# Optimization experiments

Measured on AMD Instinct MI355X. Metric: run time of the kernel, lower is better.

The kernel has to match this reference:

```python
"""One inference step of a YOCO-style hybrid decoder trunk (DEPTH layers) serving two request groups.

Layers 0..N_A_LAYERS-1 : RMSNorm -> chunked spatial-gating token MLP (gMLP SGU, causal 128-chunks, 8 channel groups) -> residual;
                         RMSNorm -> SwiGLU FFN -> residual.
After the last A layer : one shared MLA key/value side from the residual stream: RMSNorm -> W_dkv -> [latent c (RMSNorm'd), rotary key k_rope].
Layers N_A_LAYERS..    : RMSNorm -> multi-head latent attention (own query side: W_dq, q-norm, W_uq, W_o; shared W_uk, W_uv, latent, k_rope)
                         -> residual; RMSNorm -> SwiGLU FFN -> residual.
Final RMSNorm.

Inputs:
  x_prompt        (BATCH, SEQ, D_MODEL)           new sequences, positions 0..SEQ-1
  x_sample        (DEC_BATCH, DEC_SEQ, D_MODEL)   new tokens at positions PAST_LEN..PAST_LEN+DEC_SEQ-1
  cache_kv_latent (N_PHYS_PAGES, PAGE_SIZE, KV_LORA_RANK)  paged shared MLA latent of the sample group's past
  cache_k_rope    (N_PHYS_PAGES, PAGE_SIZE, QK_ROPE_DIM)   paged shared rotary key of the sample group's past
  page_table      (DEC_BATCH, PAST_LEN // PAGE_SIZE) int32 logical -> physical page
  + weights.
Returns (y_prompt, y_sample, kv_latent_prompt, k_rope_prompt, kv_latent_sample, k_rope_sample, sgu_v_sample):
  y_prompt         (BATCH, SEQ, D_MODEL)
  y_sample         (DEC_BATCH, DEC_SEQ, D_MODEL)
  kv_latent_prompt (BATCH, SEQ, KV_LORA_RANK)       new latent rows (row format of cache_kv_latent)
  k_rope_prompt    (BATCH, SEQ, QK_ROPE_DIM)        new rotary-key rows (row format of cache_k_rope)
  kv_latent_sample (DEC_BATCH, DEC_SEQ, KV_LORA_RANK)
  k_rope_sample    (DEC_BATCH, DEC_SEQ, QK_ROPE_DIM)
  sgu_v_sample     (N_A_LAYERS, DEC_BATCH, DEC_SEQ, D_SGU)  v rows of the new, partially filled chunk per A layer
"""
import functools
import jax, jax.numpy as jnp
from jax import lax

D_MODEL = 1024
BATCH = 8
SEQ = 2048
DEPTH = 4
DEC_BATCH = 128
DEC_SEQ = 1
PAST_LEN = 8192
PAGE_SIZE = 128

N_A_LAYERS = DEPTH // 2
N_B_LAYERS = DEPTH - N_A_LAYERS
CHUNK = 128
D_SGU = 2 * D_MODEL
SGU_GROUPS = 8
SGU_GROUP_DIM = D_SGU // SGU_GROUPS
N_HEADS = 16
QK_NOPE_DIM = 128
QK_ROPE_DIM = 64
V_HEAD_DIM = 128
Q_LORA_RANK = 384
KV_LORA_RANK = 256
ROPE_THETA = 10000.0
D_FF = -(-8 * D_MODEL // (3 * 256)) * 256
ATTN_SCALE = (QK_NOPE_DIM + QK_ROPE_DIM) ** -0.5
EPS = 1e-6
Q_BLOCK = 128


def rmsnorm(x, g):
    xf = x.astype(jnp.float32)
    y = xf * lax.rsqrt(jnp.mean(xf * xf, axis=-1, keepdims=True) + EPS)
    return (y * g.astype(jnp.float32)).astype(x.dtype)


def rope(x, pos):
    inv = ROPE_THETA ** (-jnp.arange(0, QK_ROPE_DIM, 2, dtype=jnp.float32) / QK_ROPE_DIM)
    ang = pos[:, None] * inv[None, :]
    ang = ang.reshape((ang.shape[0],) + (1,) * (x.ndim - 3) + (ang.shape[1],))
    cos, sin = jnp.cos(ang), jnp.sin(ang)
    x1, x2 = jnp.split(x.astype(jnp.float32), 2, axis=-1)
    return jnp.concatenate([x1 * cos - x2 * sin, x2 * cos + x1 * sin], axis=-1).astype(x.dtype)


def swiglu(h, w_in, w_out):
    g, u = jnp.split(h @ w_in, 2, axis=-1)
    return (jax.nn.silu(g) * u) @ w_out


def chunk_sgu(h, w_in, v_norm, w_s, b_s, w_out):
    z = jax.nn.gelu(h @ w_in)
    u, v = jnp.split(z, 2, axis=-1)
    v = rmsnorm(v, v_norm)
    B, L, _ = v.shape
    Lp = -(-L // CHUNK) * CHUNK
    vp = jnp.pad(v, ((0, 0), (0, Lp - L), (0, 0)))
    vc = vp.reshape(B, Lp // CHUNK, CHUNK, SGU_GROUPS, SGU_GROUP_DIM)
    ws = w_s * jnp.tril(jnp.ones((CHUNK, CHUNK), dtype=w_s.dtype))
    mixed = jnp.einsum('gts,bcsgd->bctgd', ws, vc) + jnp.transpose(b_s)[:, :, None]
    mixed = mixed.reshape(B, Lp, D_SGU)[:, :L]
    return (u * mixed) @ w_out, v


def shared_kv(h, norm_g, w_dkv, lat_norm, pos):
    ckr = rmsnorm(h, norm_g) @ w_dkv
    c = rmsnorm(ckr[..., :KV_LORA_RANK], lat_norm)
    kr = rope(ckr[..., KV_LORA_RANK:], pos)
    return c, kr


def mla_query(hn, w_dq, q_norm, w_uq, w_uk, pos):
    B, L, _ = hn.shape
    cq = rmsnorm(hn @ w_dq, q_norm)
    q = (cq @ w_uq).reshape(B, L, N_HEADS, QK_NOPE_DIM + QK_ROPE_DIM)
    q_nope, q_rope = q[..., :QK_NOPE_DIM], q[..., QK_NOPE_DIM:]
    q_rope = rope(q_rope, pos)
    q_lat = jnp.einsum('blhd,chd->blhc', q_nope, w_uk)
    return q_lat, q_rope


def attend_prompt(q_lat, q_rope, c, kr):
    B, L = q_lat.shape[:2]
    qb = min(Q_BLOCK, L)
    nb = L // qb
    ql = q_lat.reshape(B, nb, qb, N_HEADS, KV_LORA_RANK).transpose(1, 0, 2, 3, 4)
    qr = q_rope.reshape(B, nb, qb, N_HEADS, QK_ROPE_DIM).transpose(1, 0, 2, 3, 4)
    kpos = jnp.arange(L)

    def block(args):
        i, qlb, qrb = args
        s = (jnp.einsum('bqhc,bkc->bhqk', qlb, c, preferred_element_type=jnp.float32)
             + jnp.einsum('bqhr,bkr->bhqk', qrb, kr, preferred_element_type=jnp.float32)) * ATTN_SCALE
        qpos = i * qb + jnp.arange(qb)
        s = jnp.where(kpos[None, :] <= qpos[:, None], s, -jnp.inf)
        p = jax.nn.softmax(s, axis=-1).astype(c.dtype)
        return jnp.einsum('bhqk,bkc->bqhc', p, c)

    o = lax.map(block, (jnp.arange(nb), ql, qr))
    return o.transpose(1, 0, 2, 3, 4).reshape(B, L, N_HEADS, KV_LORA_RANK)


def attend_sample(q_lat, q_rope, c_new, kr_new, c_past, kr_past):
    s_past = (jnp.einsum('bqhc,bkc->bhqk', q_lat, c_past, preferred_element_type=jnp.float32)
              + jnp.einsum('bqhr,bkr->bhqk', q_rope, kr_past, preferred_element_type=jnp.float32))
    s_new = (jnp.einsum('bqhc,bkc->bhqk', q_lat, c_new, preferred_element_type=jnp.float32)
             + jnp.einsum('bqhr,bkr->bhqk', q_rope, kr_new, preferred_element_type=jnp.float32))
    n = c_new.shape[1]
    s_new = jnp.where(jnp.tril(jnp.ones((n, n), dtype=bool)), s_new, -jnp.inf)
    s = jnp.concatenate([s_past, s_new], axis=-1) * ATTN_SCALE
    p = jax.nn.softmax(s, axis=-1).astype(c_new.dtype)
    P = c_past.shape[1]
    return (jnp.einsum('bhqk,bkc->bqhc', p[..., :P], c_past)
            + jnp.einsum('bhqk,bkc->bqhc', p[..., P:], c_new))


def trunk(x, pos, attend, norm_mix, sgu_w_in, sgu_v_norm, sgu_w_s, sgu_b_s, sgu_w_out,
          norm_ffn, ffn_w_in, ffn_w_out, kv_norm, w_dkv, kv_latent_norm, w_uk, w_uv,
          w_dq, q_norm, w_uq, w_o, final_norm):
    h = x
    v_rows = []
    c = kr = None
    for l in range(DEPTH):
        hn = rmsnorm(h, norm_mix[l])
        if l < N_A_LAYERS:
            a_out, v = chunk_sgu(hn, sgu_w_in[l], sgu_v_norm[l], sgu_w_s[l], sgu_b_s[l], sgu_w_out[l])
            h = h + a_out
            v_rows.append(v)
        else:
            j = l - N_A_LAYERS
            q_lat, q_rope = mla_query(hn, w_dq[j], q_norm[j], w_uq[j], w_uk, pos)
            o_lat = attend(q_lat, q_rope, c, kr)
            o = jnp.einsum('blhc,chv->blhv', o_lat, w_uv)
            h = h + o.reshape(o.shape[0], o.shape[1], N_HEADS * V_HEAD_DIM) @ w_o[j]
        h = h + swiglu(rmsnorm(h, norm_ffn[l]), ffn_w_in[l], ffn_w_out[l])
        if l == N_A_LAYERS - 1:
            c, kr = shared_kv(h, kv_norm, w_dkv, kv_latent_norm, pos)
    return rmsnorm(h, final_norm), c, kr, jnp.stack(v_rows)


def setup_inputs(seed: int = 0) -> dict:
    key = jax.random.key(seed)
    ks = jax.random.split(key, 26)
    f32 = jnp.float32

    def w(k, shape, fan_in):
        return jax.random.normal(k, shape, f32) * fan_in ** -0.5

    def gain(k, shape):
        return 1.0 + 0.05 * jax.random.normal(k, shape, f32)

    n_pages = PAST_LEN // PAGE_SIZE
    n_used = DEC_BATCH * n_pages
    n_phys = n_used + max(1, n_used // 4)
    perm = jax.random.permutation(ks[3], n_phys)[:n_used]
    page_table = perm.reshape(DEC_BATCH, n_pages).astype(jnp.int32)

    return {
        "x_prompt": jax.random.normal(ks[0], (BATCH, SEQ, D_MODEL), f32),
        "x_sample": jax.random.normal(ks[1], (DEC_BATCH, DEC_SEQ, D_MODEL), f32),
        "cache_kv_latent": jax.random.normal(ks[2], (n_phys, PAGE_SIZE, KV_LORA_RANK), f32),
        "cache_k_rope": jax.random.normal(ks[4], (n_phys, PAGE_SIZE, QK_ROPE_DIM), f32),
        "page_table": page_table,
        "norm_mix": gain(ks[5], (DEPTH, D_MODEL)),
        "sgu_w_in": w(ks[6], (N_A_LAYERS, D_MODEL, 2 * D_SGU), D_MODEL),
        "sgu_v_norm": gain(ks[7], (N_A_LAYERS, D_SGU)),
        "sgu_w_s": 0.5 * w(ks[8], (N_A_LAYERS, SGU_GROUPS, CHUNK, CHUNK), CHUNK),
        "sgu_b_s": 1.0 + 0.1 * jax.random.normal(ks[9], (N_A_LAYERS, SGU_GROUPS, CHUNK), f32),
        "sgu_w_out": w(ks[10], (N_A_LAYERS, D_SGU, D_MODEL), D_SGU),
        "norm_ffn": gain(ks[11], (DEPTH, D_MODEL)),
        "ffn_w_in": w(ks[12], (DEPTH, D_MODEL, 2 * D_FF), D_MODEL),
        "ffn_w_out": w(ks[13], (DEPTH, D_FF, D_MODEL), D_FF),
        "kv_norm": gain(ks[14], (D_MODEL,)),
        "w_dkv": w(ks[15], (D_MODEL, KV_LORA_RANK + QK_ROPE_DIM), D_MODEL),
        "kv_latent_norm": gain(ks[16], (KV_LORA_RANK,)),
        "w_uk": w(ks[17], (KV_LORA_RANK, N_HEADS, QK_NOPE_DIM), KV_LORA_RANK),
        "w_uv": w(ks[18], (KV_LORA_RANK, N_HEADS, V_HEAD_DIM), KV_LORA_RANK),
        "w_dq": w(ks[19], (N_B_LAYERS, D_MODEL, Q_LORA_RANK), D_MODEL),
        "q_norm": gain(ks[20], (N_B_LAYERS, Q_LORA_RANK)),
        "w_uq": w(ks[21], (N_B_LAYERS, Q_LORA_RANK, N_HEADS * (QK_NOPE_DIM + QK_ROPE_DIM)), Q_LORA_RANK),
        "w_o": w(ks[22], (N_B_LAYERS, N_HEADS * V_HEAD_DIM, D_MODEL), N_HEADS * V_HEAD_DIM),
        "final_norm": gain(ks[23], (D_MODEL,)),
    }


def reference(x_prompt, x_sample, cache_kv_latent, cache_k_rope, page_table,
              norm_mix, sgu_w_in, sgu_v_norm, sgu_w_s, sgu_b_s, sgu_w_out,
              norm_ffn, ffn_w_in, ffn_w_out, kv_norm, w_dkv, kv_latent_norm, w_uk, w_uv,
              w_dq, q_norm, w_uq, w_o, final_norm):
    params = (norm_mix, sgu_w_in, sgu_v_norm, sgu_w_s, sgu_b_s, sgu_w_out,
              norm_ffn, ffn_w_in, ffn_w_out, kv_norm, w_dkv, kv_latent_norm, w_uk, w_uv,
              w_dq, q_norm, w_uq, w_o, final_norm)

    pos_p = jnp.arange(x_prompt.shape[1], dtype=jnp.float32)
    y_prompt, kv_latent_prompt, k_rope_prompt, _ = trunk(x_prompt, pos_p, attend_prompt, *params)

    n_seq, n_pages = page_table.shape
    c_past = cache_kv_latent[page_table].reshape(n_seq, n_pages * PAGE_SIZE, KV_LORA_RANK)
    kr_past = cache_k_rope[page_table].reshape(n_seq, n_pages * PAGE_SIZE, QK_ROPE_DIM)
    pos_s = jnp.arange(x_sample.shape[1], dtype=jnp.float32) + PAST_LEN
    attend_s = functools.partial(attend_sample, c_past=c_past, kr_past=kr_past)
    y_sample, kv_latent_sample, k_rope_sample, sgu_v_sample = trunk(x_sample, pos_s, attend_s, *params)

    return (y_prompt, y_sample, kv_latent_prompt, k_rope_prompt, kv_latent_sample, k_rope_sample, sgu_v_sample)
```

## Files before the change

### kernel.hip

```cpp
#include <hip/hip_runtime.h>
#include <cstdio>
#include <cstdint>

#ifndef MK_LAUNCHES
#define MK_LAUNCHES 1
#endif

#define LAS __attribute__((address_space(3)))
typedef unsigned short bf16_t;
typedef short bf16x8 __attribute__((ext_vector_type(8)));
typedef short s16x4 __attribute__((ext_vector_type(4)));
typedef float f32x2 __attribute__((ext_vector_type(2)));
typedef float f32x4 __attribute__((ext_vector_type(4)));
typedef float f32x16 __attribute__((ext_vector_type(16)));
typedef unsigned u32x2 __attribute__((ext_vector_type(2)));
typedef unsigned u32x4 __attribute__((ext_vector_type(4)));

constexpr int D = 1024, MP = 16384, MS = 128, MT = MP + MS, NPAN = 65, MPAD = NPAN * 256;
constexpr int SEQ = 2048, DSGU = 2048, DFF = 2816, QLR = 384, NH = 16, KVC = 256, RD = 64, QKD = 320, NQ = NH * QKD;
constexpr int NPAGES = 64;
constexpr float EPS = 1e-6f;
constexpr float QSCALE = 0.10411754627697264f;
constexpr int LDS_BYTES = 153600;
constexpr int LDS_MISC = 152576;
// ... 90 lines not shown
    }
    nloc = mine > 0u ? mine : 1u; nx = cnt > 0u ? cnt : 1u;
}
__device__ __forceinline__ void xcd_barrier(const XcdBarrier& b) {
    asm volatile("s_waitcnt vmcnt(0)" ::: "memory");
    __syncthreads();
    if (threadIdx.x == 0) {
        unsigned* bar = b.bar;
        __builtin_amdgcn_s_waitcnt(0);
        unsigned nloc = b.st[0], nx = b.st[1];
        if (nloc == 0u) { xcd_barrier_complete(bar, b.x, nloc, nx); b.st[0] = nloc; b.st[1] = nx; }
        const unsigned old = xb_add(&bar[XB_XSUB(b.x)], 1u);
        const unsigned gen = old / nloc;
        if (old + 1u == (gen + 1u) * nloc) {
            __builtin_amdgcn_fence(__ATOMIC_RELEASE, "agent");
            asm volatile("s_waitcnt vmcnt(0)" ::: "memory");
            const unsigned og = xb_add(&bar[XB_TOP], 1u);
            const unsigned tg = og / nx;
            if (og + 1u == (tg + 1u) * nx) xb_add(&bar[XB_TOPGEN], 1u);
            else XB_SPIN(xb_ld(&bar[XB_TOPGEN]) == tg, bar);
            __builtin_amdgcn_fence(__ATOMIC_ACQUIRE, "agent");
            xb_add(&bar[XB_XGEN(b.x)], 1u);
            asm volatile("s_waitcnt vmcnt(0)" ::: "memory");
        } else {
            XB_SPIN(xb_ld(&bar[XB_XGEN(b.x)]) == gen, bar);
            __builtin_amdgcn_fence(__ATOMIC_ACQUIRE, "agent");
            asm volatile("s_waitcnt vmcnt(0)" ::: "memory");
        }
    }
    __syncthreads();
}

namespace pg8 {
constexpr int BM = 256, BK = 64, HALF = 128, HTB = HALF * BK * 2, STAGE_BYTES = 8 * HTB, NXCD = 8, WGM = 8, NPAN_ = 65;
__host__ __device__ __forceinline__ int lds_byte(int r, int c) { const int st = (r >> 4) * 2 + (c >> 5), rr = r & 15, cc = c & 31, ob = rr * 64 + cc * 2; return st * 1024 + (ob ^ (((ob >> 9) & 1) << 5)); }
__host__ __device__ __forceinline__ void stage_rc(int b, int& R, int& C) { const int st = b / 1024, sb = b % 1024, swz = sb ^ (((sb >> 9) & 1) << 5); R = (st >> 1) * 16 + swz / 64; C = (st & 1) * 32 + (swz % 64) / 2; }
__host__ __device__ __forceinline__ int perm32(int rho) { const int n = rho >> 4, i = rho & 15; return 8 * (i >> 2) + 4 * n + (i & 3); }

struct Unit { int pm, pn, kc; };
struct Gemm { const bf16_t* A; const bf16_t* Bt; int lda, ldb, K; };

struct OrderMN {
    int nM, nN, nwg, G, c;
    __device__ void init(int nM_, int nN_, int G_, int c_) { nM = nM_; nN = nN_; nwg = nM * nN; G = G_; c = c_; }
    __device__ bool next(int i, Unit& u) const {
        const long L = (long)i * G + c; if (L >= nwg) return false;
        int wgid = (int)L; { const int q = nwg / NXCD, r = nwg % NXCD, xcd = wgid % NXCD, off = wgid / NXCD; wgid = (xcd < r ? xcd * (q + 1) : r * (q + 1) + (xcd - r) * q) + off; }
        const int nig = WGM * nN, gid = wgid / nig, fm = gid * WGM, gsz = (nM - fm) < WGM ? (nM - fm) : WGM;
        u.pm = fm + ((wgid % nig) % gsz); u.pn = (wgid % nig) / gsz; u.kc = 0; return true;
    }
    __device__ __forceinline__ int ktiles(const Gemm& g, const Unit&) const { return g.K / BK; }
    __device__ __forceinline__ const char* aptr(const Gemm& g, const Unit& u) const { return (const char*)(g.A + (size_t)u.pm * BM * g.lda); }
    __device__ __forceinline__ const char* bptr(const Gemm& g, const Unit& u) const { return (const char*)(g.Bt + (size_t)u.pn * BM * g.ldb); }
};

template <class Epi, class Sched>
__device__ __forceinline__ void gemm_phase(LAS unsigned char* lds, const Gemm g, const Sched& S, const Epi& E, int wv) {
    const int tid = opaque_tid(wv), wid = __builtin_amdgcn_readfirstlane(tid >> 6), lane = tid & 63, wr = wid >> 2, wc = wid & 3, fr = lane & 15, fq = lane >> 4;
    unsigned voffA[2], voffB[2];
#pragma unroll
    for (int i = 0; i < 2; ++i) { int R, C; stage_rc(tid * 16 + i * 8192, R, C); const int Rb = Epi::PERM ? ((R & ~31) + perm32(R & 31)) : R;
        voffA[i] = (unsigned)(R * g.lda + C) * 2u; voffB[i] = (unsigned)(Rb * g.ldb + C) * 2u; }
    const size_t kstep = (size_t)(BK * 2);
    const size_t hsA = (size_t)HALF * g.lda * 2, hsB = (size_t)HALF * g.ldb * 2;
    const unsigned ldsw = (unsigned)wid * 1024u;
    const int aoff = lds_byte(wr * 64 + fr, fq * 8), boff = lds_byte(wc * 32 + fr, fq * 8);
#define PG8_SA(b, h) (((b) * 2 + (h)) * HTB)
// ... 572 lines not shown
    const bf16_t* Hb = c.wsp<bf16_t>(WS_HB); const float* ssp = c.wsp<float>(WS_SSP); const float* gn = c.in(23); const float* slab = c.wsp<float>(WS_SLAB);
    for (int row = c.bid * 8 + wave_; row < MT; row += c.G * 8) {
        f32x4 h[4]; float sq = 0.f;
#pragma unroll
        for (int i = 0; i < 4; ++i) { const int col = i * 256 + lane_ * 4; const u32x2 b = *(const u32x2*)(Hb + (size_t)row * D + col); h[i] = (f32x4){bf_lo(b.x), bf_hi(b.x), bf_lo(b.y), bf_hi(b.y)};
            if (row >= MP) { for (int k = 0; k < 11; ++k) h[i] += *(const f32x4*)(slab + ((size_t)k * MS + (row - MP)) * D + col); sq += rsum4(h[i]); } }
        if (row >= MP) {
#pragma unroll
            for (int o = 32; o >= 1; o >>= 1) sq += shfl_xor_l(sq, o, lane_);
        } else {
#pragma unroll
            for (int k = 0; k < 4; ++k) { const f32x4 pz = *(const f32x4*)(ssp + (size_t)row * 32 + 4 * k); sq += (pz[0] + pz[1]) + (pz[2] + pz[3]); } }
        const float rstd = rsqrtf(sq * (1.0f / D) + EPS);
        float* o = row < MP ? c.out + O_YP + (size_t)row * D : c.out + O_YS + (size_t)(row - MP) * D;
#pragma unroll
        for (int i = 0; i < 4; ++i) { const int col = i * 256 + lane_ * 4; *(f32x4*)(o + col) = h[i] * rstd * *(const f32x4*)(gn + col); } }
}

#define AT_BAR() do { asm volatile("s_waitcnt lgkmcnt(0)" ::: "memory"); __builtin_amdgcn_s_barrier(); asm volatile("" ::: "memory"); } while (0)

__device__ __forceinline__ int kswz(int row) { return (((row >> 1) & 1) << 2) | ((row >> 2) & 3); }
__device__ __forceinline__ int vswz(int row) { return ((row & 3) << 2) | ((row >> 2) & 3); }
constexpr int A3_KB = 24576, A3_VB = 16384, A3_V0 = 2 * A3_KB;
struct A3Src { unsigned koff[3]; unsigned krope; unsigned voff[2]; };
__device__ __forceinline__ void attn3_issue(LAS unsigned char* lds, const unsigned char* ws, const A3Src& a, int t, int buf, int w) {
#pragma unroll
    for (int i = 0; i < 3; ++i) { const unsigned off = a.koff[i] + (unsigned)t * (((a.krope >> i) & 1u) ? 64u * QKD * 2u : 64u * 128u * 2u);
        __builtin_amdgcn_global_load_lds((const unsigned*)(ws + off), (LAS unsigned*)(lds + buf * A3_KB + (i * 8 + w) * 1024), 16, 0, 0); }
#pragma unroll
    for (int i = 0; i < 2; ++i)
        __builtin_amdgcn_global_load_lds((const unsigned*)(ws + (a.voff[i] + (unsigned)t * (64u * 128u * 2u))), (LAS unsigned*)(lds + A3_V0 + buf * A3_VB + (i * 8 + w) * 1024), 16, 0, 0);
}
template <int BUF>
__device__ __forceinline__ void attn3_tile(LAS unsigned char* lds, const unsigned char* ws, const A3Src& a, int t, int tn, int qw0, int w, int lane,
                                           const bf16x8 (&Qf)[12], f32x16 (&O)[4], float& mref, float& lsum) {
    const int h = lane >> 5, qr = lane & 31, blk16 = (lane >> 4) & 1, q4 = (lane & 15) >> 2, p = lane & 3;
    asm volatile("s_waitcnt vmcnt(0)" ::: "memory");
    AT_BAR();
    if (tn >= 0) attn3_issue(lds, ws, a, tn, BUF ^ 1, w);
    LAS unsigned char* kbuf = lds + BUF * A3_KB; LAS unsigned char* vbuf = lds + A3_V0 + BUF * A3_VB;
    unsigned kl = qr * 384, kx = (h ^ kswz(qr)) * 16, vl = (4 * h + q4) * 256 + 8 * (p & 1), vx = (((2 * blk16 + (p >> 1)) ^ h ^ (q4 << 2))) * 16;
    asm volatile("" : "+v"(kl), "+v"(kx), "+v"(vl), "+v"(vx));
#define A3_LDK(blk, ks) (*(const LAS bf16x8*)(kbuf + (kl + (kx ^ (32u * ((ks) & 3)))) + 128 * ((ks) >> 2) + 32 * (blk) * 384))
#define A3_QKS(blk, S, CHUNK, ks) do { \
              if constexpr ((ks) + RD - 1 < 12) kf[((ks) + RD - 1) % RD] = A3_LDK(blk, (ks) + RD - 1); \
              S = __builtin_amdgcn_mfma_f32_32x32x16_bf16(kf[(ks) % RD], Qf[ks], S, 0, 0, 0); \
              CHUNK(ks); \
              __builtin_amdgcn_sched_barrier(0); } while (0)
#define A3_QK(blk, S, CHUNK, RD_) do { constexpr int RD = RD_; bf16x8 kf[RD]; \
          _Pragma("unroll") for (int r = 0; r < 16; ++r) S[r] = 0.f; \
          _Pragma("unroll") for (int i = 0; i < RD - 1; ++i) kf[i] = A3_LDK(blk, i); \
          __builtin_amdgcn_s_setprio(1); \
          A3_QKS(blk, S, CHUNK, 0); A3_QKS(blk, S, CHUNK, 1); A3_QKS(blk, S, CHUNK, 2); A3_QKS(blk, S, CHUNK, 3); A3_QKS(blk, S, CHUNK, 4); A3_QKS(blk, S, CHUNK, 5); \
          A3_QKS(blk, S, CHUNK, 6); A3_QKS(blk, S, CHUNK, 7); A3_QKS(blk, S, CHUNK, 8); A3_QKS(blk, S, CHUNK, 9); A3_QKS(blk, S, CHUNK, 10); A3_QKS(blk, S, CHUNK, 11); \
          __builtin_amdgcn_s_setprio(0); } while (0)
#define A3_NOCHUNK(ks) do { } while (0)
    const unsigned vb = (unsigned)(size_t)lds + vl + BUF * A3_VB;
#define A3_LDV(blk, dst, i) do { \
            asm volatile("ds_read_b64_tr_b16 %0, %1 offset:%2" : "=&v"(dst[0]) : "v"(vb + (vx ^ (unsigned)(64 * ((i) & 3)))), "n"(A3_V0 + (32 * (blk) + 16 * ((i) >> 2)) * 256)); \
            asm volatile("ds_read_b64_tr_b16 %0, %1 offset:%2" : "=&v"(dst[1]) : "v"(vb + (vx ^ (unsigned)(64 * ((i) & 3) + 32))), "n"(A3_V0 + (32 * (blk) + 16 * ((i) >> 2) + 8) * 256)); } while (0)
#define A3_PVS(blk, P, i) do { \
              if constexpr ((i) + VD - 1 < 8) A3_LDV(blk, vf[((i) + VD - 1) % VD], (i) + VD - 1); \
              asm volatile("s_waitcnt lgkmcnt(%2)" : "+v"(vf[(i) % VD][0]), "+v"(vf[(i) % VD][1]) : "n"((i) + VD - 1 < 8 ? 2 * (VD - 1) : 2 * (7 - (i)))); \
              { u32x4 t4; t4.x = vf[(i) % VD][0].x; t4.y = vf[(i) % VD][0].y; t4.z = vf[(i) % VD][1].x; t4.w = vf[(i) % VD][1].y; \
                O[(i) & 3] = __builtin_amdgcn_mfma_f32_32x32x16_bf16(__builtin_bit_cast(bf16x8, t4), P[(i) >> 2], O[(i) & 3], 0, 0, 0); } \
              __builtin_amdgcn_sched_barrier(0); } while (0)
#define A3_PV(blk, P) do { constexpr int VD = 4; u32x2 vf[VD][2]; \
          A3_LDV(blk, vf[0], 0); A3_LDV(blk, vf[1], 1); A3_LDV(blk, vf[2], 2); \
          __builtin_amdgcn_s_setprio(1); \
          A3_PVS(blk, P, 0); A3_PVS(blk, P, 1); A3_PVS(blk, P, 2); A3_PVS(blk, P, 3); A3_PVS(blk, P, 4); A3_PVS(blk, P, 5); A3_PVS(blk, P, 6); A3_PVS(blk, P, 7); \
          __builtin_amdgcn_s_setprio(0); } while (0)
#define A3_SM(S, P) do { float mx = S[0]; \
        _Pragma("unroll") for (int r = 1; r < 16; ++r) mx = fmaxf(mx, S[r]); \
        mx = fmaxf(mx, shfl_xor_l(mx, 32, lane)); \
        if (__any(mx > mref + 8.0f)) { const float mn = fmaxf(mref, mx), alpha = fast_exp2(mref - mn); \
            _Pragma("unroll") for (int cb = 0; cb < 4; ++cb) \
                _Pragma("unroll") for (int r = 0; r < 16; ++r) O[cb][r] *= alpha; \
            lsum *= alpha; mref = mn; } \
        { float ps = 0.f; unsigned pk[8]; \
          _Pragma("unroll") for (int r = 0; r < 16; r += 2) { const float p0 = fast_exp2(S[r] - mref), p1 = fast_exp2(S[r + 1] - mref); ps += p0 + p1; pk[r >> 1] = cvt_pk_bf16(p0, p1); } \
          lsum += ps; \
          _Pragma("unroll") for (int s2 = 0; s2 < 2; ++s2) { u32x4 t4; t4.x = pk[4 * s2]; t4.y = pk[4 * s2 + 1]; t4.z = pk[4 * s2 + 2]; t4.w = pk[4 * s2 + 3]; P[s2] = __builtin_bit_cast(bf16x8, t4); } } } while (0)
#define A3_BLOCK(blk) do { f32x16 S; bf16x8 P[2]; \
        A3_QK(blk, S, A3_NOCHUNK, 5); \
        if (64 * t + 32 * (blk) == qw0) {             \
            _Pragma("unroll") for (int r = 0; r < 16; ++r) { const int key = (r & 3) + 8 * (r >> 2) + 4 * h; if (key > qr) S[r] = -1e30f; } } \
        A3_SM(S, P); \
        A3_PV(blk, P); } while (0)
    if (64 * t <= qw0 + 31) {
        A3_BLOCK(0);
        if (64 * t + 32 <= qw0 + 31) A3_BLOCK(1);
    }
#undef A3_BLOCK
#undef A3_PVS
#undef A3_LDK
#undef A3_QK
#undef A3_QKS
#undef A3_NOCHUNK
#undef A3_LDV
#undef A3_PV
#undef A3_SM
}
template <int rev> __device__ __forceinline__ void attn3_item(const Ctx& c, int b, int head, int qblk) {
    PH_IDS;
    const bf16_t* QH = c.wsp<bf16_t>(WS_QH); bf16_t* OV = c.wsp<bf16_t>(WS_OV);
    LAS unsigned char* lds = c.lds; const int lane = lane_, w = wave_, h = lane >> 5, qr = lane & 31;
    const int qw0 = 256 * qblk + 32 * w, nt = 4 * (qblk + 1);
    static_assert(WS_END < (size_t)4 << 30, "32-bit workspace offsets");
    const unsigned kn0 = (unsigned)(WS_KN + (size_t)(b * NH + head) * SEQ * 128 * 2), vh0 = (unsigned)(WS_VH + (size_t)(b * NH + head) * SEQ * 128 * 2), kr0 = (unsigned)(WS_KVB + ((size_t)b * SEQ * QKD + KVC) * 2);
    A3Src a; a.krope = 0u;
#pragma unroll
    for (int i = 0; i < 3; ++i) { const int Gq = (i * 8 + w) * 64 + lane, r = Gq / 24, chp = Gq - r * 24, ch = chp ^ kswz(r);
        if (ch < 16) a.koff[i] = kn0 + (unsigned)(r * 128 + ch * 8) * 2u; else { a.koff[i] = kr0 + (unsigned)(r * QKD + (ch - 16) * 8) * 2u; a.krope |= 1u << i; } }
#pragma unroll
    for (int i = 0; i < 2; ++i) { const int Gq = (i * 8 + w) * 64 + lane, r = Gq >> 4, chp = Gq & 15, ch = chp ^ vswz(r); a.voff[i] = vh0 + (unsigned)(r * 128 + ch * 8) * 2u; }
    AT_BAR();
    constexpr int step = rev ? -1 : 1; int t = rev ? nt - 1 : 0;
    attn3_issue(lds, c.ws, a, t, 0, w);
    bf16x8 Qf[12];
    { const bf16_t* qrow = QH + ((size_t)b * SEQ + qw0 + qr) * 3072 + head * 192 + 8 * h;
#pragma unroll
      for (int ks = 0; ks < 12; ++ks) Qf[ks] = *(const bf16x8*)(qrow + 16 * ks); }
    f32x16 O[4];
#pragma unroll
    for (int cb = 0; cb < 4; ++cb)
#pragma unroll
        for (int r = 0; r < 16; ++r) O[cb][r] = 0.f;
    float mref = -1e30f, lsum = 0.f;
    for (int i = 0; i < nt; i += 2, t += 2 * step) {
        attn3_tile<0>(lds, c.ws, a, t, t + step, qw0, w, lane, Qf, O, mref, lsum);
        attn3_tile<1>(lds, c.ws, a, t + step, i + 2 < nt ? t + 2 * step : -1, qw0, w, lane, Qf, O, mref, lsum);
    }
    lsum += shfl_xor_l(lsum, 32, lane);
    const float inv = 1.0f / lsum;
    bf16_t* orow = OV + ((size_t)b * SEQ + qw0 + qr) * 2048 + head * 128 + 8 * h;
#pragma unroll
    for (int cb = 0; cb < 4; ++cb)
#pragma unroll
        for (int j = 0; j < 2; ++j) { u32x2 ga, gb;
            ga.x = cvt_pk_bf16(O[cb][8 * j] * inv, O[cb][8 * j + 1] * inv); ga.y = cvt_pk_bf16(O[cb][8 * j + 2] * inv, O[cb][8 * j + 3] * inv);
            gb.x = cvt_pk_bf16(O[cb][8 * j + 4] * inv, O[cb][8 * j + 5] * inv); gb.y = cvt_pk_bf16(O[cb][8 * j + 6] * inv, O[cb][8 * j + 7] * inv);
            { const auto r = __builtin_amdgcn_permlane32_swap(ga.x, gb.x, false, false); ga.x = r[0]; gb.x = r[1]; }
            { const auto r = __builtin_amdgcn_permlane32_swap(ga.y, gb.y, false, false); ga.y = r[0]; gb.y = r[1]; }
            *(u32x4*)(orow + 32 * cb + 16 * j) = (u32x4){ga.x, ga.y, gb.x, gb.y}; }
}

__device__ __forceinline__ void attn_pair(const Ctx& c, int pr) {
    const int b = pr & 7, head = (pr >> 3) & 15, x = pr >> 7;
    for (int k = 0; k < 2; ++k) attn3_item<0>(c, b, head, k ? x : 7 - x);
}

template <int SUB, int PASS> __device__ __forceinline__ void dec_load_half(f32x4 (&R)[12], const float* const (&pkv)[4], const float* const (&pkr)[4], const unsigned char* cp, int hh, int hd, int g, int lane) {
    const int tt = hh >> 1, pi = tt >> 3, key0 = (tt & 7) * 16;
    const float* kc = (pi == 0 ? pkv[0] : pi == 1 ? pkv[1] : pi == 2 ? pkv[2] : pkv[3]) + (size_t)(key0 + 8 * SUB) * KVC + 4 * lane;
#pragma unroll
    for (int r = 0; r < 8; ++r) R[r] = *((const f32x4*)(kc + r * KVC));
    if (SUB == 1) {
        const float* kr = (pi == 0 ? pkr[0] : pi == 1 ? pkr[1] : pi == 2 ? pkr[2] : pkr[3]) + (size_t)(key0 + hd) * RD + 8 * g;
        R[8] = *((const f32x4*)kr); R[9] = *((const f32x4*)(kr + 4)); R[10] = *((const f32x4*)(kr + 32)); R[11] = *((const f32x4*)(kr + 36));
    }
}
template <int T, int sub, int PASS> __device__ __forceinline__ void dec_compute_half(const f32x4 (&R)[12], f32x4 (&S)[2], LAS unsigned char* vt, const LAS unsigned char* qs, unsigned char* cp, int tt, int hd, int g, int lane) {
#pragma unroll
    for (int r = 0; r < 8; ++r) { const int row = 16 * T + 8 * sub + r; const f32x4 x = R[r];
        u32x2 w; w.x = cvt_pk_bf16(x[0], x[1]); w.y = cvt_pk_bf16(x[2], x[3]);
        *(LAS u32x2*)(vt + row * 512 + (((lane >> 1) ^ ((row & 7) << 1)) * 16) + 8 * (lane & 1)) = w;
        if ((r & 3) == 3) __builtin_amdgcn_sched_barrier(0); }
    if (sub == 1) {
        const int vrow = 16 * T + hd; f32x4 s4 = (f32x4){0.f, 0.f, 0.f, 0.f};
#pragma unroll
        for (int ks = 0; ks < 10; ++ks) { u32x4 a4; int w0, w1;
            if (ks < 8) { a4 = *(const LAS u32x4*)(vt + vrow * 512 + (((4 * ks + g) ^ ((vrow & 7) << 1)) * 16));
                w0 = __builtin_amdgcn_cvt_pk_fp8_f32(__uint_as_float(a4.x << 16), __uint_as_float(a4.x & 0xffff0000u), 0, false);
                w0 = __builtin_amdgcn_cvt_pk_fp8_f32(__uint_as_float(a4.y << 16), __uint_as_float(a4.y & 0xffff0000u), w0, true);
                w1 = __builtin_amdgcn_cvt_pk_fp8_f32(__uint_as_float(a4.z << 16), __uint_as_float(a4.z & 0xffff0000u), 0, false);
                w1 = __builtin_amdgcn_cvt_pk_fp8_f32(__uint_as_float(a4.w << 16), __uint_as_float(a4.w & 0xffff0000u), w1, true); }
            else { const f32x4 x0 = R[8 + 2 * (ks - 8)], x1 = R[9 + 2 * (ks - 8)];
                a4.x = cvt_pk_bf16(x0[0], x0[1]); a4.y = cvt_pk_bf16(x0[2], x0[3]); a4.z = cvt_pk_bf16(x1[0], x1[1]); a4.w = cvt_pk_bf16(x1[2], x1[3]);
                w0 = __builtin_amdgcn_cvt_pk_fp8_f32(x0[0], x0[1], 0, false); w0 = __builtin_amdgcn_cvt_pk_fp8_f32(x0[2], x0[3], w0, true);
                w1 = __builtin_amdgcn_cvt_pk_fp8_f32(x1[0], x1[1], 0, false); w1 = __builtin_amdgcn_cvt_pk_fp8_f32(x1[2], x1[3], w1, true); }
            *(u32x2*)(cp + ((size_t)(tt * 10 + ks) * 512 + lane * 8)) = (u32x2){(unsigned)w0, (unsigned)w1};
            const bf16x8 qv = *(const LAS bf16x8*)(qs + ks * 1024 + lane * 16);
// ... 110 lines not shown
            if (old == 1u) { __builtin_amdgcn_fence(__ATOMIC_ACQUIRE, "agent"); asm volatile("s_waitcnt vmcnt(0)" ::: "memory"); }
            flag[0] = old; }
        __syncthreads();
        if (flag[0] == 1u) {
            const float* cn = c.out + O_KLS + (size_t)seq * KVC; const float* kn = c.out + O_KRS + (size_t)seq * RD;
            LAS float* sself = (LAS float*)(lds + 131072 + 2304);
#pragma unroll
            for (int q = 0; q < 2; ++q) { const int hh = 2 * w2 + q; const bf16_t* qh = QF + (size_t)row * NQ + hh * QKD; float s = 0.f;
#pragma unroll
                for (int i = 0; i < 5; ++i) { const int d = lane2 + 64 * i; const float kvv = d < KVC ? cn[d] : kn[d - KVC]; s += __uint_as_float((unsigned)qh[d] << 16) * kvv; }
#pragma unroll
                for (int o = 32; o >= 1; o >>= 1) s += shfl_xor_l(s, o, lane2);
                if (lane2 == 0) sself[hh] = s; }
            __syncthreads();
            const int idx = tid2 * 8, hh = idx >> 8, cc = idx & 255; const int ia = seq * 2, ib = seq * 2 + 1;
            const f32x2 ma = *(const f32x2*)(PML + ((size_t)ia * 16 + hh) * 2), mb = *(const f32x2*)(PML + ((size_t)ib * 16 + hh) * 2); const float ssf = sself[hh];
            const float M = fmaxf(fmaxf(ma.x, mb.x), ssf), ea = fast_exp2(ma.x - M), eb = fast_exp2(mb.x - M), es = fast_exp2(ssf - M), inv = 1.0f / (ma.y * ea + mb.y * eb + es);
            float o[8];
#pragma unroll
            for (int q = 0; q < 2; ++q) { const f32x4 xa = *(const f32x4*)(PO + ((size_t)ia * 16 + hh) * KVC + cc + 4 * q), xb = *(const f32x4*)(PO + ((size_t)ib * 16 + hh) * KVC + cc + 4 * q), xc = *(const f32x4*)(cn + cc + 4 * q);
#pragma unroll
                for (int i = 0; i < 4; ++i) o[4 * q + i] = (xa[i] * ea + xb[i] * eb + xc[i] * es) * inv; }
            u32x4 wv; wv.x = cvt_pk_bf16(o[0], o[1]); wv.y = cvt_pk_bf16(o[2], o[3]); wv.z = cvt_pk_bf16(o[4], o[5]); wv.w = cvt_pk_bf16(o[6], o[7]);
            *(u32x4*)(OL + (size_t)row * 4096 + hh * KVC + cc) = wv;
        }
    }
}

template <int PASS> __device__ __forceinline__ void phase_attn(const Ctx& c, int j) {
    if (c.G == 256) {
        const int b = c.bid & 7, k = (c.bid >> 3) & 7, team = c.bid >> 6, dslot = (4 * b + team) % 3; int r = 0;
        for (int slot = 0; slot < 3; ++slot) {
            if (slot == dslot) decode_item<PASS>(c, j, c.bid);
            else { attn3_item<0>(c, b, 4 * team + r, k); attn3_item<1>(c, b, 4 * team + r + 1, 7 - k); r += 2; }
        }
        return;
    }
    int pr = c.bid; const int dslot = (c.bid & 127) % 3;
    for (int slot = 0; slot < 3; ++slot) {
        if (slot == dslot) { for (int it = c.bid; it < 256; it += c.G) decode_item<PASS>(c, j, it); }
        else if (pr < 512) { attn_pair(c, pr); pr += c.G; }
    }
    for (; pr < 512; pr += c.G) attn_pair(c, pr);
}
__device__ __forceinline__ void phase_attn_prompt(const Ctx& c) { for (int pr = c.bid; pr < 512; pr += c.G) attn_pair(c, pr); }
__device__ __forceinline__ void phase_attn_decode(const Ctx& c, int j) { for (int it = c.bid; it < 256; it += c.G) decode_item<0>(c, j, it); }

struct Args { const void* in[24]; float* out; unsigned char* ws; int ph_lo, ph_hi; };
enum { K_KVUP = 50, K_PRO = 0, K_ABS, K_SGU, K_MIX, K_RES_SGU, K_FFN_IN, K_FFN_OUT, K_KVQ, K_KVFIN, K_DQ1, K_Q, K_ATTN, K_UV, K_WO, K_FINAL, K_FIX_MID, K_FIX_OUT, K_ATTN_P, K_ATTN_D };

template <int KIND> __device__ __forceinline__ void run_phase(const Ctx& c, int l) {
    LAS unsigned char* lds = c.lds; bf16_t* Hb = c.wsp<bf16_t>(WS_HB);
    const int j = l - 2, s_in = 2 * l, s_mid = 2 * l + 1, s_out = 2 * l + 2;
    if constexpr (KIND == K_PRO) phase_prologue(c);
    if constexpr (KIND == K_ABS) { pg8::Gemm g{c.wsp<bf16_t>(WS_UKP), c.wsp<bf16_t>(WS_UQP), 256, 256, 256}; OrderAbs S{c.G, c.bid}; EpiAbs E{c.wsp<bf16_t>(WS_WQ)}; pg8::gemm_phase(lds, g, S, E, c.wv); }
    if constexpr (KIND == K_SGU) { pg8::Gemm g{Hb, c.wsp<bf16_t>(WS_W1) + (size_t)l * 4096 * D, D, D, D}; OrderRes S; S.init(16, D / 256, c.G, c.bid);
        EpiSgu E{c.ss(s_in), c.wsp<bf16_t>(WS_U), c.wsp<bf16_t>(WS_V), c.wsp<float>(WS_SSP), c.wsp<float>(WS_SLAB2)}; pg8::gemm_phase(lds, g, S, E, c.wv); }
    if constexpr (KIND == K_MIX) phase_mix(c, l);
    if constexpr (KIND == K_RES_SGU) { pg8::Gemm g{c.wsp<bf16_t>(WS_U), c.wsp<bf16_t>(WS_W3) + (size_t)l * D * DSGU, DSGU, DSGU, DSGU}; OrderRes S; S.init(4, DSGU / 256, c.G, c.bid);
        EpiRes E{Hb, c.wsp<float>(WS_SSP), c.wsp<float>(WS_SLAB), Hb}; pg8::gemm_phase(lds, g, S, E, c.wv);
        { const int F = c.G > 32 ? 32 : 0; if (c.bid >= F) { if (l == 0) fill_wo(c, c.bid - F, c.G - F); else fill_q(c, c.bid - F, c.G - F); } } }
    if constexpr (KIND == K_FIX_MID) phase_fix(c, l < 2 ? DSGU / 256 : 2048 / 256, s_mid);
    if constexpr (KIND == K_FIX_OUT) phase_fix(c, DFF / 256, s_out);
    if constexpr (KIND == K_FFN_IN) { pg8::Gemm g{Hb, c.wsp<bf16_t>(WS_W4) + (size_t)l * 2 * DFF * D, D, D, D}; pg8::OrderMN S; S.init(NPAN, 22, c.G, c.bid);
        EpiFfn E{c.ss(s_mid), c.wsp<bf16_t>(WS_F)}; pg8::gemm_phase(lds, g, S, E, c.wv);
        { const int F = c.G > 150 ? 150 : 0; if (l < 3 && c.bid >= F) conv_ffn_w(c, l + 1, c.bid - F, c.G - F); } }
    if constexpr (KIND == K_FFN_OUT) { pg8::Gemm g{c.wsp<bf16_t>(WS_F), c.wsp<bf16_t>(WS_W5) + (size_t)l * D * DFF, DFF, DFF, DFF}; OrderRes S; S.init(4, DFF / 256, c.G, c.bid);
// ... 112 lines not shown
```

Measured before the change: 3.161 ms.

## Simplify prompt attention tile loop, drop reverse traversal, narrow GEMM group width

The attention tile routine is rewritten from macro chains into plain unrolled loops. It now uses compiler LDS transpose-read intrinsics instead of inline asm with fixed lgkmcnt waits. The reverse key-tile traversal variant is removed, so every item walks keys forward. Separately, the GEMM workgroup swizzle group height drops from 8 to 4, which changes L2 reuse across tiles. Letting the compiler schedule the LDS reads may lose the hand-tuned wait placement.

```diff
diff --git a/kernel.hip b/kernel.hip
--- a/kernel.hip
+++ b/kernel.hip
@@ -146,7 +146,7 @@
 }
 
 namespace pg8 {
-constexpr int BM = 256, BK = 64, HALF = 128, HTB = HALF * BK * 2, STAGE_BYTES = 8 * HTB, NXCD = 8, WGM = 8, NPAN_ = 65;
+constexpr int BM = 256, BK = 64, HALF = 128, HTB = HALF * BK * 2, STAGE_BYTES = 8 * HTB, NXCD = 8, WGM = 4, NPAN_ = 65;
 __host__ __device__ __forceinline__ int lds_byte(int r, int c) { const int st = (r >> 4) * 2 + (c >> 5), rr = r & 15, cc = c & 31, ob = rr * 64 + cc * 2; return st * 1024 + (ob ^ (((ob >> 9) & 1) << 5)); }
 __host__ __device__ __forceinline__ void stage_rc(int b, int& R, int& C) { const int st = b / 1024, sb = b % 1024, swz = sb ^ (((sb >> 9) & 1) << 5); R = (st >> 1) * 16 + swz / 64; C = (st & 1) * 32 + (swz % 64) / 2; }
 __host__ __device__ __forceinline__ int perm32(int rho) { const int n = rho >> 4, i = rho & 15; return 8 * (i >> 2) + 4 * n + (i & 3); }
@@ -785,76 +785,73 @@
         __builtin_amdgcn_global_load_lds((const unsigned*)(ws + (a.voff[i] + (unsigned)t * (64u * 128u * 2u))), (LAS unsigned*)(lds + A3_V0 + buf * A3_VB + (i * 8 + w) * 1024), 16, 0, 0);
 }
 template <int BUF>
-__device__ __forceinline__ void attn3_tile(LAS unsigned char* lds, const unsigned char* ws, const A3Src& a, int t, int tn, int qw0, int w, int lane,
+__device__ __forceinline__ void attn3_tile(LAS unsigned char* lds, const unsigned char* ws, const A3Src& a, int t, int nt, int qw0, int w, int lane,
                                            const bf16x8 (&Qf)[12], f32x16 (&O)[4], float& mref, float& lsum) {
     const int h = lane >> 5, qr = lane & 31, blk16 = (lane >> 4) & 1, q4 = (lane & 15) >> 2, p = lane & 3;
     asm volatile("s_waitcnt vmcnt(0)" ::: "memory");
     AT_BAR();
-    if (tn >= 0) attn3_issue(lds, ws, a, tn, BUF ^ 1, w);
+    if (t + 1 < nt) attn3_issue(lds, ws, a, t + 1, BUF ^ 1, w);
     LAS unsigned char* kbuf = lds + BUF * A3_KB; LAS unsigned char* vbuf = lds + A3_V0 + BUF * A3_VB;
-    unsigned kl = qr * 384, kx = (h ^ kswz(qr)) * 16, vl = (4 * h + q4) * 256 + 8 * (p & 1), vx = (((2 * blk16 + (p >> 1)) ^ h ^ (q4 << 2))) * 16;
-    asm volatile("" : "+v"(kl), "+v"(kx), "+v"(vl), "+v"(vx));
-#define A3_LDK(blk, ks) (*(const LAS bf16x8*)(kbuf + (kl + (kx ^ (32u * ((ks) & 3)))) + 128 * ((ks) >> 2) + 32 * (blk) * 384))
-#define A3_QKS(blk, S, CHUNK, ks) do { \
-              if constexpr ((ks) + RD - 1 < 12) kf[((ks) + RD - 1) % RD] = A3_LDK(blk, (ks) + RD - 1); \
-              S = __builtin_amdgcn_mfma_f32_32x32x16_bf16(kf[(ks) % RD], Qf[ks], S, 0, 0, 0); \
-              CHUNK(ks); \
-              __builtin_amdgcn_sched_barrier(0); } while (0)
-#define A3_QK(blk, S, CHUNK, RD_) do { constexpr int RD = RD_; bf16x8 kf[RD]; \
-          _Pragma("unroll") for (int r = 0; r < 16; ++r) S[r] = 0.f; \
-          _Pragma("unroll") for (int i = 0; i < RD - 1; ++i) kf[i] = A3_LDK(blk, i); \
-          __builtin_amdgcn_s_setprio(1); \
-          A3_QKS(blk, S, CHUNK, 0); A3_QKS(blk, S, CHUNK, 1); A3_QKS(blk, S, CHUNK, 2); A3_QKS(blk, S, CHUNK, 3); A3_QKS(blk, S, CHUNK, 4); A3_QKS(blk, S, CHUNK, 5); \
-          A3_QKS(blk, S, CHUNK, 6); A3_QKS(blk, S, CHUNK, 7); A3_QKS(blk, S, CHUNK, 8); A3_QKS(blk, S, CHUNK, 9); A3_QKS(blk, S, CHUNK, 10); A3_QKS(blk, S, CHUNK, 11); \
-          __builtin_amdgcn_s_setprio(0); } while (0)
-#define A3_NOCHUNK(ks) do { } while (0)
-    const unsigned vb = (unsigned)(size_t)lds + vl + BUF * A3_VB;
-#define A3_LDV(blk, dst, i) do { \
-            asm volatile("ds_read_b64_tr_b16 %0, %1 offset:%2" : "=&v"(dst[0]) : "v"(vb + (vx ^ (unsigned)(64 * ((i) & 3)))), "n"(A3_V0 + (32 * (blk) + 16 * ((i) >> 2)) * 256)); \
-            asm volatile("ds_read_b64_tr_b16 %0, %1 offset:%2" : "=&v"(dst[1]) : "v"(vb + (vx ^ (unsigned)(64 * ((i) & 3) + 32))), "n"(A3_V0 + (32 * (blk) + 16 * ((i) >> 2) + 8) * 256)); } while (0)
-#define A3_PVS(blk, P, i) do { \
-              if constexpr ((i) + VD - 1 < 8) A3_LDV(blk, vf[((i) + VD - 1) % VD], (i) + VD - 1); \
-              asm volatile("s_waitcnt lgkmcnt(%2)" : "+v"(vf[(i) % VD][0]), "+v"(vf[(i) % VD][1]) : "n"((i) + VD - 1 < 8 ? 2 * (VD - 1) : 2 * (7 - (i)))); \
-              { u32x4 t4; t4.x = vf[(i) % VD][0].x; t4.y = vf[(i) % VD][0].y; t4.z = vf[(i) % VD][1].x; t4.w = vf[(i) % VD][1].y; \
-                O[(i) & 3] = __builtin_amdgcn_mfma_f32_32x32x16_bf16(__builtin_bit_cast(bf16x8, t4), P[(i) >> 2], O[(i) & 3], 0, 0, 0); } \
-              __builtin_amdgcn_sched_barrier(0); } while (0)
-#define A3_PV(blk, P) do { constexpr int VD = 4; u32x2 vf[VD][2]; \
-          A3_LDV(blk, vf[0], 0); A3_LDV(blk, vf[1], 1); A3_LDV(blk, vf[2], 2); \
-          __builtin_amdgcn_s_setprio(1); \
-          A3_PVS(blk, P, 0); A3_PVS(blk, P, 1); A3_PVS(blk, P, 2); A3_PVS(blk, P, 3); A3_PVS(blk, P, 4); A3_PVS(blk, P, 5); A3_PVS(blk, P, 6); A3_PVS(blk, P, 7); \
-          __builtin_amdgcn_s_setprio(0); } while (0)
-#define A3_SM(S, P) do { float mx = S[0]; \
-        _Pragma("unroll") for (int r = 1; r < 16; ++r) mx = fmaxf(mx, S[r]); \
-        mx = fmaxf(mx, shfl_xor_l(mx, 32, lane)); \
-        if (__any(mx > mref + 8.0f)) { const float mn = fmaxf(mref, mx), alpha = fast_exp2(mref - mn); \
-            _Pragma("unroll") for (int cb = 0; cb < 4; ++cb) \
-                _Pragma("unroll") for (int r = 0; r < 16; ++r) O[cb][r] *= alpha; \
-            lsum *= alpha; mref = mn; } \
-        { float ps = 0.f; unsigned pk[8]; \
-          _Pragma("unroll") for (int r = 0; r < 16; r += 2) { const float p0 = fast_exp2(S[r] - mref), p1 = fast_exp2(S[r + 1] - mref); ps += p0 + p1; pk[r >> 1] = cvt_pk_bf16(p0, p1); } \
-          lsum += ps; \
-          _Pragma("unroll") for (int s2 = 0; s2 < 2; ++s2) { u32x4 t4; t4.x = pk[4 * s2]; t4.y = pk[4 * s2 + 1]; t4.z = pk[4 * s2 + 2]; t4.w = pk[4 * s2 + 3]; P[s2] = __builtin_bit_cast(bf16x8, t4); } } } while (0)
-#define A3_BLOCK(blk) do { f32x16 S; bf16x8 P[2]; \
-        A3_QK(blk, S, A3_NOCHUNK, 5); \
-        if (64 * t + 32 * (blk) == qw0) {             \
-            _Pragma("unroll") for (int r = 0; r < 16; ++r) { const int key = (r & 3) + 8 * (r >> 2) + 4 * h; if (key > qr) S[r] = -1e30f; } } \
-        A3_SM(S, P); \
-        A3_PV(blk, P); } while (0)
-    if (64 * t <= qw0 + 31) {
-        A3_BLOCK(0);
-        if (64 * t + 32 <= qw0 + 31) A3_BLOCK(1);
-    }
-#undef A3_BLOCK
-#undef A3_PVS
+    const int sk = kswz(qr);
+#pragma unroll
+    for (int blk = 0; blk < 2; ++blk) {
+        const int kb0 = 64 * t + 32 * blk;
+        if (kb0 > qw0 + 31) break;
+        f32x16 S;
+#pragma unroll
+        for (int r = 0; r < 16; ++r) S[r] = 0.f;
+#define A3_LDK(ks) (*(const LAS bf16x8*)(kbuf + (32 * blk + qr) * 384 + (((2 * (ks) + h) ^ sk) * 16)))
+        { constexpr int RD = 5; bf16x8 kf[RD];
+#pragma unroll
+          for (int i = 0; i < RD - 1; ++i) kf[i] = A3_LDK(i);
+          __builtin_amdgcn_s_setprio(1);
+#pragma unroll
+          for (int ks = 0; ks < 12; ++ks) {
+              if (ks + RD - 1 < 12) kf[(ks + RD - 1) % RD] = A3_LDK(ks + RD - 1);
+              S = __builtin_amdgcn_mfma_f32_32x32x16_bf16(kf[ks % RD], Qf[ks], S, 0, 0, 0);
+              __builtin_amdgcn_sched_barrier(0); }
+          __builtin_amdgcn_s_setprio(0); }
 #undef A3_LDK
-#undef A3_QK
-#undef A3_QKS
-#undef A3_NOCHUNK
+        if (kb0 == qw0) {
+#pragma unroll
+            for (int r = 0; r < 16; ++r) { const int key = (r & 3) + 8 * (r >> 2) + 4 * h; if (key > qr) S[r] = -1e30f; }
+        }
+        float mx = S[0];
+#pragma unroll
+        for (int r = 1; r < 16; ++r) mx = fmaxf(mx, S[r]);
+        mx = fmaxf(mx, shfl_xor_l(mx, 32, lane));
+        if (__any(mx > mref + 8.0f)) { const float mn = fmaxf(mref, mx), alpha = fast_exp2(mref - mn);
+#pragma unroll
+            for (int cb = 0; cb < 4; ++cb)
+#pragma unroll
+                for (int r = 0; r < 16; ++r) O[cb][r] *= alpha;
+            lsum *= alpha; mref = mn; }
+        bf16x8 P[2];
+        { float ps = 0.f; unsigned pk[8];
+#pragma unroll
+          for (int r = 0; r < 16; r += 2) { const float p0 = fast_exp2(S[r] - mref), p1 = fast_exp2(S[r + 1] - mref); ps += p0 + p1; pk[r >> 1] = cvt_pk_bf16(p0, p1); }
+          lsum += ps;
+#pragma unroll
+          for (int s2 = 0; s2 < 2; ++s2) { u32x4 t4; t4.x = pk[4 * s2]; t4.y = pk[4 * s2 + 1]; t4.z = pk[4 * s2 + 2]; t4.w = pk[4 * s2 + 3]; P[s2] = __builtin_bit_cast(bf16x8, t4); } }
+        { constexpr int VD = 4; bf16x8 vf[VD];
+#define A3_LDV(dst, i) do { const int s_ = (i) >> 2, cb_ = (i) & 3; _Pragma("unroll") for (int t2 = 0; t2 < 2; ++t2) { const int row = 32 * blk + 16 * s_ + 8 * t2 + 4 * h + q4; \
+            const int ch = (4 * cb_ + 2 * blk16 + (p >> 1)) ^ vswz(row); \
+            const s16x4 v = __builtin_amdgcn_ds_read_tr16_b64_v4i16((LAS s16x4*)(vbuf + row * 256 + ch * 16 + 8 * (p & 1))); \
+            dst[4 * t2 + 0] = v[0]; dst[4 * t2 + 1] = v[1]; dst[4 * t2 + 2] = v[2]; dst[4 * t2 + 3] = v[3]; } } while (0)
+#pragma unroll
+          for (int i = 0; i < VD - 1; ++i) A3_LDV(vf[i], i);
+          __builtin_amdgcn_s_setprio(1);
+#pragma unroll
+          for (int i = 0; i < 8; ++i) {
+              if (i + VD - 1 < 8) A3_LDV(vf[(i + VD - 1) % VD], i + VD - 1);
+              O[i & 3] = __builtin_amdgcn_mfma_f32_32x32x16_bf16(vf[i % VD], P[i >> 2], O[i & 3], 0, 0, 0);
+              __builtin_amdgcn_sched_barrier(0); }
+          __builtin_amdgcn_s_setprio(0);
 #undef A3_LDV
-#undef A3_PV
-#undef A3_SM
-}
-template <int rev> __device__ __forceinline__ void attn3_item(const Ctx& c, int b, int head, int qblk) {
+        }
+    }
+}
+__device__ __forceinline__ void attn3_item(const Ctx& c, int b, int head, int qblk) {
     PH_IDS;
     const bf16_t* QH = c.wsp<bf16_t>(WS_QH); bf16_t* OV = c.wsp<bf16_t>(WS_OV);
     LAS unsigned char* lds = c.lds; const int lane = lane_, w = wave_, h = lane >> 5, qr = lane & 31;
@@ -868,8 +865,7 @@
 #pragma unroll
     for (int i = 0; i < 2; ++i) { const int Gq = (i * 8 + w) * 64 + lane, r = Gq >> 4, chp = Gq & 15, ch = chp ^ vswz(r); a.voff[i] = vh0 + (unsigned)(r * 128 + ch * 8) * 2u; }
     AT_BAR();
-    constexpr int step = rev ? -1 : 1; int t = rev ? nt - 1 : 0;
-    attn3_issue(lds, c.ws, a, t, 0, w);
+    attn3_issue(lds, c.ws, a, 0, 0, w);
     bf16x8 Qf[12];
     { const bf16_t* qrow = QH + ((size_t)b * SEQ + qw0 + qr) * 3072 + head * 192 + 8 * h;
 #pragma unroll
@@ -880,9 +876,9 @@
 #pragma unroll
         for (int r = 0; r < 16; ++r) O[cb][r] = 0.f;
     float mref = -1e30f, lsum = 0.f;
-    for (int i = 0; i < nt; i += 2, t += 2 * step) {
-        attn3_tile<0>(lds, c.ws, a, t, t + step, qw0, w, lane, Qf, O, mref, lsum);
-        attn3_tile<1>(lds, c.ws, a, t + step, i + 2 < nt ? t + 2 * step : -1, qw0, w, lane, Qf, O, mref, lsum);
+    for (int t0 = 0; t0 < nt; t0 += 2) {
+        attn3_tile<0>(lds, c.ws, a, t0, nt, qw0, w, lane, Qf, O, mref, lsum);
+        attn3_tile<1>(lds, c.ws, a, t0 + 1, nt, qw0, w, lane, Qf, O, mref, lsum);
     }
     lsum += shfl_xor_l(lsum, 32, lane);
     const float inv = 1.0f / lsum;
@@ -900,7 +896,7 @@
 
 __device__ __forceinline__ void attn_pair(const Ctx& c, int pr) {
     const int b = pr & 7, head = (pr >> 3) & 15, x = pr >> 7;
-    for (int k = 0; k < 2; ++k) attn3_item<0>(c, b, head, k ? x : 7 - x);
+    for (int k = 0; k < 2; ++k) attn3_item(c, b, head, k ? x : 7 - x);
 }
 
 template <int SUB, int PASS> __device__ __forceinline__ void dec_load_half(f32x4 (&R)[12], const float* const (&pkv)[4], const float* const (&pkr)[4], const unsigned char* cp, int hh, int hd, int g, int lane) {
@@ -1077,7 +1073,7 @@
         const int b = c.bid & 7, k = (c.bid >> 3) & 7, team = c.bid >> 6, dslot = (4 * b + team) % 3; int r = 0;
         for (int slot = 0; slot < 3; ++slot) {
             if (slot == dslot) decode_item<PASS>(c, j, c.bid);
-            else { attn3_item<0>(c, b, 4 * team + r, k); attn3_item<1>(c, b, 4 * team + r + 1, 7 - k); r += 2; }
+            else { for (int e = 0; e < 2; ++e, ++r) attn3_item(c, b, 4 * team + r, (r & 1) ? 7 - k : k); }
         }
         return;
     }
```

Measured after the change: 3.149 ms. No clear change (-0.4%).
